# Performance work log

Measured on AMD Instinct MI355X. Metric: run time of the kernel, lower is better.

Reference implementation:

```python
import jax, jax.numpy as jnp
from jax import lax

D_MODEL = 2048
BATCH = 1
SEQ = 8192
DEPTH = 2

GRID_W = 64
CTX_LEN = 256
HEAD_DIM = 128
N_Q_HEADS = D_MODEL // HEAD_DIM
N_KV_HEADS = N_Q_HEADS // 4
GQA_GROUP = N_Q_HEADS // N_KV_HEADS
WINDOW = 128
BLOCK = 128
ROPE_AXIS_DIM = HEAD_DIM // 2
ROPE_PAIRS = ROPE_AXIS_DIM // 2
ROPE_BASE = 10000.0
POOL_WINDOWS = (2, 4, 8, 16)
POOL_WIDTH = D_MODEL // 2
POOL_GROUP = POOL_WIDTH // len(POOL_WINDOWS)
CONV_WIDTH = D_MODEL // 2
N_BRANCHES = 3
D_FF = 256 * ((8 * D_MODEL // 3 + 255) // 256)
N_MODS = 9
EPS = 1e-6
NEG_INF = -1e30

ATTN_WIDTH = N_Q_HEADS * HEAD_DIM
KV_WIDTH = N_KV_HEADS * HEAD_DIM
Q_OFF = 0
K_OFF = Q_OFF + ATTN_WIDTH
V_OFF = K_OFF + KV_WIDTH
POOL_OFF = V_OFF + KV_WIDTH
CB_OFF = POOL_OFF + POOL_WIDTH
CC_OFF = CB_OFF + CONV_WIDTH
CX_OFF = CC_OFF + CONV_WIDTH
GATE_OFF = CX_OFF + CONV_WIDTH
IN_COLS = GATE_OFF + N_BRANCHES * D_MODEL


def rms_norm(x, g):
    xf = x.astype(jnp.float32)
    y = xf * lax.rsqrt(jnp.mean(xf * xf, axis=-1, keepdims=True) + EPS)
    return (y * g.astype(jnp.float32)).astype(x.dtype)


def modulate(xn, shift, scale):
    return xn * (1 + scale) + shift


def swiglu(x, wi, wo):
    g, u = jnp.split(x @ wi, 2, axis=-1)
    return (jax.nn.silu(g) * u) @ wo


def axial_rope_tables(L):
    rows = L // GRID_W
    r = jnp.repeat(jnp.arange(rows, dtype=jnp.float32), GRID_W)
    col = jnp.tile(jnp.arange(GRID_W, dtype=jnp.float32), rows)
    inv = ROPE_BASE ** (-jnp.arange(ROPE_PAIRS, dtype=jnp.float32) / ROPE_PAIRS)
    ang = jnp.stack([r[:, None] * inv, col[:, None] * inv], axis=1)
    return jnp.cos(ang), jnp.sin(ang)


def apply_axial_rope(t, cos, sin):
    B, L, H, _ = t.shape
    tt = t.reshape(B, L, H, 2, ROPE_AXIS_DIM)
    t1, t2 = tt[..., :ROPE_PAIRS], tt[..., ROPE_PAIRS:]
    c = cos[None, :, None].astype(t.dtype)
    s = sin[None, :, None].astype(t.dtype)
    out = jnp.concatenate([t1 * c - t2 * s, t2 * c + t1 * s], axis=-1)
    return out.reshape(B, L, H, HEAD_DIM)


def windowed_attention(q, k, v, kc, vc, sink):
    B, L = q.shape[0], q.shape[1]
    nb = L // BLOCK
    qb = q.reshape(B, nb, BLOCK, N_KV_HEADS, GQA_GROUP, HEAD_DIM)

    def band(t):
        tb = t.reshape(B, nb, BLOCK, N_KV_HEADS, HEAD_DIM)
        tp = jnp.pad(tb, ((0, 0), (1, 1), (0, 0), (0, 0), (0, 0)))
        return jnp.concatenate([tp[:, :-2], tp[:, 1:-1], tp[:, 2:]], axis=2)

    kb, vb = band(k), band(v)
    scale = HEAD_DIM ** -0.5
    s_loc = jnp.einsum('bnqhgd,bnshd->bnhgqs', qb, kb).astype(jnp.float32) * scale
    s_ctx = jnp.einsum('bnqhgd,bchd->bnhgqc', qb, kc).astype(jnp.float32) * scale
    blk = jnp.arange(nb)[:, None, None]
    qpos = blk * BLOCK + jnp.arange(BLOCK)[None, :, None]
    kpos = (blk - 1) * BLOCK + jnp.arange(3 * BLOCK)[None, None, :]
    valid = (jnp.abs(kpos - qpos) <= WINDOW) & (kpos >= 0) & (kpos < L)
    s_loc = jnp.where(valid[None, :, None, None], s_loc, NEG_INF)
    s_sink = jnp.broadcast_to(
        sink.astype(jnp.float32).reshape(1, 1, N_KV_HEADS, GQA_GROUP, 1, 1), s_loc.shape[:-1] + (1,))
    p = jax.nn.softmax(jnp.concatenate([s_loc, s_ctx, s_sink], axis=-1), axis=-1)
    n_loc = 3 * BLOCK
    p_loc = p[..., :n_loc].astype(v.dtype)
    p_ctx = p[..., n_loc:n_loc + kc.shape[1]].astype(v.dtype)
    o = (jnp.einsum('bnhgqs,bnshd->bnqhgd', p_loc, vb)
         + jnp.einsum('bnhgqc,bchd->bnqhgd', p_ctx, vc))
    return o.reshape(B, L, ATTN_WIDTH)


def context_attention(q, k, v, sink):
    B, Lc = q.shape[0], q.shape[1]
    qg = q.reshape(B, Lc, N_KV_HEADS, GQA_GROUP, HEAD_DIM)
    s = jnp.einsum('bqhgd,bkhd->bhgqk', qg, k).astype(jnp.float32) * (HEAD_DIM ** -0.5)
    s_sink = jnp.broadcast_to(
        sink.astype(jnp.float32).reshape(1, N_KV_HEADS, GQA_GROUP, 1, 1), s.shape[:-1] + (1,))
    p = jax.nn.softmax(jnp.concatenate([s, s_sink], axis=-1), axis=-1)[..., :-1].astype(v.dtype)
    o = jnp.einsum('bhgqk,bkhd->bqhgd', p, v)
    return o.reshape(B, Lc, ATTN_WIDTH)


def multiscale_pool(u, pool_w, pool_scale):
    B, L, _ = u.shape
    uf = u.astype(jnp.float32)
    cs = jnp.concatenate([jnp.zeros((B, 1, POOL_WIDTH), jnp.float32), jnp.cumsum(uf, axis=1)], axis=1)
    t = jnp.arange(L)
    means = []
    for gi, w in enumerate(POOL_WINDOWS):
        lo = jnp.clip(t - w // 2, 0, L - 1)
        hi = jnp.clip(t + (w - w // 2) - 1, 0, L - 1)
        seg = cs[:, :, gi * POOL_GROUP:(gi + 1) * POOL_GROUP]
        cnt = (hi - lo + 1).astype(jnp.float32)[None, :, None]
        means.append((seg[:, hi + 1] - seg[:, lo]) / cnt)
    y = (jnp.concatenate(means, axis=-1) - uf).astype(u.dtype)
    y = jnp.einsum('blgc,gcd->blgd', y.reshape(B, L, len(POOL_WINDOWS), POOL_GROUP), pool_w)
    return y.reshape(B, L, POOL_WIDTH) * pool_scale


def short_conv(v, w):
    vp = jnp.pad(v, ((0, 0), (1, 1), (0, 0)))
    return vp[:, :-2] * w[0] + vp[:, 1:-1] * w[1] + vp[:, 2:] * w[2]


def parallel_merge(p, attn_o, pool_w, pool_scale, conv_w, w_attn_out, w_pool_out, w_conv_out, w_o):
    y_attn = attn_o @ w_attn_out
    y_pool = multiscale_pool(p[..., POOL_OFF:CB_OFF], pool_w, pool_scale) @ w_pool_out
    b_gate = p[..., CB_OFF:CC_OFF]
    c_gate = p[..., CC_OFF:CX_OFF]
    xv = p[..., CX_OFF:GATE_OFF]
    y_conv = (b_gate * short_conv(c_gate * xv, conv_w)) @ w_conv_out
    g = jax.nn.sigmoid(p[..., GATE_OFF:IN_COLS].astype(jnp.float32)).astype(p.dtype)
    g = g.reshape(p.shape[:-1] + (N_BRANCHES, D_MODEL))
    merged = g[..., 0, :] * y_attn + g[..., 1, :] * y_pool + g[..., 2, :] * y_conv
    return merged @ w_o


def setup_inputs(seed: int = 0) -> dict:
    key = jax.random.key(seed)
    ks = jax.random.split(key, 24)

    def dense(k, shape, fan_in, gain=1.0):
        return jax.random.normal(k, shape, jnp.float32) * (gain * fan_in ** -0.5)

    def near_one(k, shape, s):
        return 1.0 + s * jax.random.normal(k, shape, jnp.float32)

    D, F = D_MODEL, D_FF
    return {
        "x": jax.random.normal(ks[0], (BATCH, SEQ, D), jnp.float32),
        "c": jax.random.normal(ks[1], (BATCH, D), jnp.float32),
        "ctx": jax.random.normal(ks[2], (BATCH, CTX_LEN, D), jnp.float32),
        "c_ctx": jax.random.normal(ks[3], (D,), jnp.float32),
        "w_ada": dense(ks[4], (DEPTH, D, N_MODS * D), D, 0.5),
        "b_ada": 0.01 * jax.random.normal(ks[5], (DEPTH, N_MODS * D), jnp.float32),
        "norm_g": near_one(ks[6], (DEPTH, 3, D), 0.05),
        "ffn1_wi": dense(ks[7], (DEPTH, D, 2 * F), D),
        "ffn1_wo": dense(ks[8], (DEPTH, F, D), F),
        "w_in": dense(ks[9], (DEPTH, D, IN_COLS), D),
        "attn_sink": 0.5 * jax.random.normal(ks[10], (DEPTH, N_Q_HEADS), jnp.float32),
        "pool_w": dense(ks[11], (DEPTH, len(POOL_WINDOWS), POOL_GROUP, POOL_GROUP), POOL_GROUP),
        "pool_scale": near_one(ks[12], (DEPTH, POOL_WIDTH), 0.1),
        "conv_w": dense(ks[13], (DEPTH, 3, CONV_WIDTH), 3),
        "w_attn_out": dense(ks[14], (DEPTH, ATTN_WIDTH, D), ATTN_WIDTH),
        "w_pool_out": dense(ks[15], (DEPTH, POOL_WIDTH, D), POOL_WIDTH),
        "w_conv_out": dense(ks[16], (DEPTH, CONV_WIDTH, D), CONV_WIDTH),
        "w_o": dense(ks[17], (DEPTH, D, D), D),
        "ffn2_wi": dense(ks[18], (DEPTH, D, 2 * F), D),
        "ffn2_wo": dense(ks[19], (DEPTH, F, D), F),
        "final_g": near_one(ks[20], (D,), 0.05),
    }


def reference(x, c, ctx, c_ctx, w_ada, b_ada, norm_g, ffn1_wi, ffn1_wo, w_in, attn_sink, pool_w,
              pool_scale, conv_w, w_attn_out, w_pool_out, w_conv_out, w_o, ffn2_wi, ffn2_wo, final_g):
    B, L, D = x.shape
    Lc = ctx.shape[1]
    cos, sin = axial_rope_tables(L)
    h, hc = x, ctx
    for l in range(DEPTH):
        last = l == DEPTH - 1
        m = (jax.nn.silu(c) @ w_ada[l] + b_ada[l]).reshape(B, N_MODS, 1, D)
        mc = (jax.nn.silu(c_ctx) @ w_ada[l] + b_ada[l]).reshape(N_MODS, 1, 1, D)

        h = h + 0.5 * m[:, 2] * swiglu(
            modulate(rms_norm(h, norm_g[l, 0]), m[:, 0], m[:, 1]), ffn1_wi[l], ffn1_wo[l])
        hc = hc + 0.5 * mc[2] * swiglu(
            modulate(rms_norm(hc, norm_g[l, 0]), mc[0], mc[1]), ffn1_wi[l], ffn1_wo[l])

        xn = modulate(rms_norm(h, norm_g[l, 1]), m[:, 3], m[:, 4])
        xc = modulate(rms_norm(hc, norm_g[l, 1]), mc[3], mc[4])
        if last:
            kv_c = xc @ w_in[l][:, K_OFF:POOL_OFF]
        else:
            pc = xc @ w_in[l]
            kv_c = pc[..., K_OFF:POOL_OFF]
        kc = kv_c[..., :KV_WIDTH].reshape(B, Lc, N_KV_HEADS, HEAD_DIM)
        vc = kv_c[..., KV_WIDTH:].reshape(B, Lc, N_KV_HEADS, HEAD_DIM)

        p = xn @ w_in[l]
        q = apply_axial_rope(p[..., Q_OFF:K_OFF].reshape(B, L, N_Q_HEADS, HEAD_DIM), cos, sin)
        k = apply_axial_rope(p[..., K_OFF:V_OFF].reshape(B, L, N_KV_HEADS, HEAD_DIM), cos, sin)
        v = p[..., V_OFF:POOL_OFF].reshape(B, L, N_KV_HEADS, HEAD_DIM)
        attn = windowed_attention(q, k, v, kc, vc, attn_sink[l])
        h = h + m[:, 5] * parallel_merge(p, attn, pool_w[l], pool_scale[l], conv_w[l],
                                         w_attn_out[l], w_pool_out[l], w_conv_out[l], w_o[l])
        if not last:
            qc = pc[..., Q_OFF:K_OFF].reshape(B, Lc, N_Q_HEADS, HEAD_DIM)
            attn_c = context_attention(qc, kc, vc, attn_sink[l])
            hc = hc + mc[5] * parallel_merge(pc, attn_c, pool_w[l], pool_scale[l], conv_w[l],
                                             w_attn_out[l], w_pool_out[l], w_conv_out[l], w_o[l])

        h = h + 0.5 * m[:, 8] * swiglu(
            modulate(rms_norm(h, norm_g[l, 2]), m[:, 6], m[:, 7]), ffn2_wi[l], ffn2_wo[l])
        if not last:
            hc = hc + 0.5 * mc[8] * swiglu(
                modulate(rms_norm(hc, norm_g[l, 2]), mc[6], mc[7]), ffn2_wi[l], ffn2_wo[l])
    return rms_norm(h, final_g)
```

## Files before the change

kernel.hip:

```cpp
#include <hip/hip_runtime.h>
#include <cstdio>
#include <cstdint>
namespace pg8 {
#define PG8_LAS __attribute__((address_space(3)))
typedef unsigned short bf16_t;
typedef short bf16x8 __attribute__((ext_vector_type(8)));
typedef float f32x4 __attribute__((ext_vector_type(4)));
typedef unsigned u32x4 __attribute__((ext_vector_type(4)));
constexpr int BM = 256, BK = 64, HALF = 128, HTB = HALF * BK * 2  , STAGE_BYTES = 8 * HTB, NXCD = 8, WGM = 8;

__host__ __device__ __forceinline__ int lds_byte(int r, int c) { const int st = (r >> 4) * 2 + (c >> 5), rr = r & 15, cc = c & 31, ob = rr * 64 + cc * 2; return st * 1024 + (ob ^ (((ob >> 9) & 1) << 5)); }
__host__ __device__ __forceinline__ void stage_rc(int b, int& R, int& C) { const int st = b / 1024, sb = b % 1024, swz = sb ^ (((sb >> 9) & 1) << 5); R = (st >> 1) * 16 + swz / 64; C = (st & 1) * 32 + (swz % 64) / 2; }
__host__ __device__ __forceinline__ int perm32(int rho) { const int n = rho >> 4, i = rho & 15; return 8 * (i >> 2) + 4 * n + (i & 3); }

struct Unit { int pm, pn, seg; };
struct Gemm { const bf16_t* A; const bf16_t* Bt; int K; };

struct StaticOrder {
    int nM, nN, nwg, G, c, ntk;
    __host__ __device__ void init(int M, int N, int K, int G_, int c_) { nM = M / BM; nN = N / BM; nwg = nM * nN; G = G_; c = c_; ntk = K / BK; }
    __device__ __forceinline__ int koff(const Unit&) const { return 0; }
    __device__ __forceinline__ int nt(const Unit&) const { return ntk; }
    __host__ __device__ bool next(int i, Unit& u) const {
        const long L = (long)i * G + c; if (L >= nwg) return false;
// ... 433 lines not shown
constexpr size_t WS_XN = 484 * MiB;
constexpr size_t WS_ACT = 517 * MiB;
constexpr size_t WS_P = 608 * MiB;
constexpr size_t WS_ACAT = 823 * MiB;
constexpr size_t WS_Y3 = 889 * MiB;
constexpr size_t WS_MRG = 988 * MiB;
constexpr size_t WS_C = 1021 * MiB;
constexpr size_t WS_END = 1087 * MiB;
static_assert((size_t)MALL * NIN * 2 <= 215 * MiB && (size_t)MALL * FF * 2 <= 91 * MiB && (size_t)MALL * D * 4 <= 66 * MiB && (size_t)MALL * D * 2 <= 33 * MiB, "d_ws map");
constexpr int CW_Q = 1024;
constexpr int CW_BAR = 4096;

constexpr int RING_OFF = 0, RING_BYTES = 131072;
constexpr int LDSCTL_OFF = RING_BYTES, MISC_OFF = LDSCTL_OFF + 320;
constexpr int LDS_BYTES = 147456;

#define GAS __attribute__((address_space(1)))
#define LAS __attribute__((address_space(3)))
typedef unsigned short bf16;
typedef unsigned v4u __attribute__((ext_vector_type(4)));
typedef unsigned v2u __attribute__((ext_vector_type(2)));
typedef float f32x4 __attribute__((ext_vector_type(4)));
typedef float f32x2 __attribute__((ext_vector_type(2)));
typedef GAS unsigned gu32;
#define RLX_AGENT __ATOMIC_RELAXED, __HIP_MEMORY_SCOPE_AGENT
#define LDS_WAIT() asm volatile("s_waitcnt lgkmcnt(0)" ::: "memory")
#define VM_WAIT() asm volatile("s_waitcnt vmcnt(0)" ::: "memory")
__device__ __forceinline__ unsigned f2bf(float f) { unsigned u = __builtin_bit_cast(unsigned, f); return (u + 0x7fffu + ((u >> 16) & 1u)) >> 16; }
__device__ __forceinline__ unsigned pk2(float lo, float hi) { return f2bf(lo) | (f2bf(hi) << 16); }
__device__ __forceinline__ float bflo(unsigned w) { return __builtin_bit_cast(float, w << 16); }
__device__ __forceinline__ float bfhi(unsigned w) { return __builtin_bit_cast(float, w & 0xffff0000u); }
__device__ __forceinline__ float bf2f(bf16 b) { return __builtin_bit_cast(float, (unsigned)b << 16); }
__device__ __forceinline__ float sigmoidf_(float x) { return 1.0f / (1.0f + __expf(-x)); }
__device__ __forceinline__ float siluf_(float x) { return x / (1.0f + __expf(-x)); }

#define XB_TMO      128
#define XB_XCNT(j)  (256  + 64 * (j))
#define XB_XSUB(j)  (1280 + 64 * (j))
#define XB_XGEN(j)  (2304 + 64 * (j))
#define XB_TOP      3328
#define XB_TOPGEN   3392
#define XCD_BAR_WORDS 3456
#define XB_SPIN_CAP (1u << 18)

__device__ __forceinline__ unsigned xb_ld(unsigned* p)              { return __hip_atomic_load(p, __ATOMIC_RELAXED, __HIP_MEMORY_SCOPE_AGENT); }
__device__ __forceinline__ unsigned xb_add(unsigned* p, unsigned v) { return __hip_atomic_fetch_add(p, v, __ATOMIC_RELAXED, __HIP_MEMORY_SCOPE_AGENT); }
__device__ __forceinline__ unsigned xb_xcc_id() { return (unsigned)__builtin_amdgcn_s_getreg((3 << 11) | 20) & 0xFu; }
#define XB_SPIN(cond, bar) do { unsigned _sp = 0; while (cond) { __builtin_amdgcn_s_sleep(1); \
    if ((++_sp & 255u) == 0u) { if (xb_ld(&(bar)[XB_TMO])) break; if (_sp > XB_SPIN_CAP) { atomicAdd(&(bar)[XB_TMO], 1u); break; } } } } while (0)

struct XcdBarrier {
    unsigned* bar; unsigned x;
    volatile LAS unsigned* st;
};

__device__ __forceinline__ XcdBarrier xcd_barrier_post(unsigned* bar, volatile LAS unsigned* st, int tid) {
    XcdBarrier b; b.bar = bar; b.x = xb_xcc_id(); b.st = st;
    if (tid == 0) (void)xb_add(&bar[XB_XCNT(b.x)], 1u);
    return b;
}
__device__ __forceinline__ void xcd_barrier_complete(unsigned* bar, unsigned x, unsigned& nloc, unsigned& nx) {
    const unsigned G = gridDim.x * gridDim.y * gridDim.z;
    unsigned sum, cnt, mine, sp = 0u;
    for (;;) {
        sum = 0u; cnt = 0u; mine = 0u;
#pragma unroll
        for (unsigned j = 0; j < 16; ++j) { const unsigned c = xb_ld(&bar[XB_XCNT(j)]); sum += c; cnt += (c > 0u) ? 1u : 0u; mine = (j == x) ? c : mine; }
        if (sum == G) break;
        __builtin_amdgcn_s_sleep(1);
        if ((++sp & 255u) == 0u) { if (xb_ld(&bar[XB_TMO])) break; if (sp > XB_SPIN_CAP) { atomicAdd(&bar[XB_TMO], 1u); break; } }
    }
    nloc = mine > 0u ? mine : 1u; nx = cnt > 0u ? cnt : 1u;
}

__device__ __forceinline__ void xcd_barrier(const XcdBarrier& b, int tid) {
    asm volatile("s_waitcnt vmcnt(0)" ::: "memory");
    __syncthreads();
    if (tid == 0) {
        unsigned* bar = b.bar;
        __builtin_amdgcn_s_waitcnt(0);
        unsigned nloc = b.st[0], nx = b.st[1];
        if (nloc == 0u) { xcd_barrier_complete(bar, b.x, nloc, nx); b.st[0] = nloc; b.st[1] = nx; }
        const unsigned old = xb_add(&bar[XB_XSUB(b.x)], 1u);
        const unsigned gen = old / nloc;
        if (old + 1u == (gen + 1u) * nloc) {
            __builtin_amdgcn_fence(__ATOMIC_RELEASE, "agent");
            asm volatile("s_waitcnt vmcnt(0)" ::: "memory");
            const unsigned og = xb_add(&bar[XB_TOP], 1u);
            const unsigned tg = og / nx;
            if (og + 1u == (tg + 1u) * nx) xb_add(&bar[XB_TOPGEN], 1u);
            else XB_SPIN(xb_ld(&bar[XB_TOPGEN]) == tg, bar);
            __builtin_amdgcn_fence(__ATOMIC_ACQUIRE, "agent");
            xb_add(&bar[XB_XGEN(b.x)], 1u);
            asm volatile("s_waitcnt vmcnt(0)" ::: "memory");
        } else {
            XB_SPIN(xb_ld(&bar[XB_XGEN(b.x)]) == gen, bar);
            __builtin_amdgcn_fence(__ATOMIC_ACQUIRE, "agent");
            asm volatile("s_waitcnt vmcnt(0)" ::: "memory");
        }
    }
    __syncthreads();
}


struct Args { const float* in[21]; float* out; unsigned char* ws; int ph_lo, ph_hi; };
struct Frame {
    LAS unsigned char* lds;
    volatile LAS unsigned* MISC;
    gu32* ctl;
    int tid, wave;
    int vcu, G;
    float* out;
    unsigned char* ws;
};
__device__ __forceinline__ float wave_sum(float v, int lane) {
#pragma unroll
    for (int o = 1; o < 64; o <<= 1) v += __builtin_bit_cast(float, __builtin_amdgcn_ds_bpermute((lane ^ o) << 2, __builtin_bit_cast(int, v)));
    return v;
}
__constant__ float ROPE_INV[32] = {1.f, 0.749894261f, 0.562341332f, 0.421696514f, 0.316227764f, 0.237137377f, 0.177827939f, 0.133352131f, 0.100000001f, 0.0749894157f, 0.0562341325f, 0.0421696529f,
    0.0316227749f, 0.0237137377f, 0.0177827943f, 0.0133352149f, 0.00999999978f, 0.00749894185f, 0.00562341325f, 0.00421696482f, 0.00316227763f, 0.00237137359f, 0.00177827943f, 0.00133352145f,
    0.00100000005f, 0.000749894243f, 0.000562341302f, 0.000421696517f, 0.000316227757f, 0.00023713737f, 0.00017782794f, 0.00013335215f};

template <int MODE> __device__ __forceinline__ int rowmap(int n) {
    if (MODE == 1) { const int bj = n >= FF ? 1 : 0, j = n - bj * FF; return (j >> 7) * 256 + bj * 128 + (j & 127); }
    if (MODE == 2) { if (n >= 2560) return n; const int h = n >> 7, d = n & 127, axis = d >> 6, nn = (d >> 5) & 1, pi = d & 31, wc = axis * 2 + (pi >> 4), fq = (pi >> 2) & 3, i = pi & 3; return h * 128 + 32 * wc + 8 * fq + 4 * nn + i; }
    return n;
}
template <int MODE>
__device__ __forceinline__ void xpose_item(const float* W, int N, bf16* WT, int ldk, int koff, LAS float* scr, int item, int lane) {
    const int nblk = N / 32, kb = item / nblk, nb = item % nblk, k0 = 64 * kb, n0 = 32 * nb;
#pragma unroll 8
    for (int i = 0; i < 32; ++i) { const int kk = 2 * i + (lane >> 5); scr[kk * 33 + (lane & 31)] = W[(size_t)(k0 + kk) * N + n0 + (lane & 31)]; }
    LDS_WAIT(); asm volatile("" ::: "memory");
    const int c = lane & 7;
#pragma unroll
    for (int j = 0; j < 4; ++j) { const int n = (lane >> 3) + 8 * j; const LAS float* s = scr + (8 * c) * 33 + n;
        v4u o; o.x = pk2(s[0 * 33], s[1 * 33]); o.y = pk2(s[2 * 33], s[3 * 33]); o.z = pk2(s[4 * 33], s[5 * 33]); o.w = pk2(s[6 * 33], s[7 * 33]);
        *(GAS v4u*)(WT + (size_t)rowmap<MODE>(n0 + n) * ldk + koff + k0 + 8 * c) = o; }
    LDS_WAIT(); asm volatile("" ::: "memory");
}
__device__ __forceinline__ void sincos_d(double a, float& c, float& s) {
    const double TWO_PI = 6.283185307179586476925, HALF_PI = 1.570796326794896619231;
    const double n = __builtin_rint(a * (1.0 / TWO_PI)); double r = a - n * TWO_PI;
    const double q = __builtin_rint(r * (1.0 / HALF_PI)); const double y = r - q * HALF_PI, y2 = y * y;
    const double sy = y * (1.0 - y2 / 6.0 * (1.0 - y2 / 20.0 * (1.0 - y2 / 42.0 * (1.0 - y2 / 72.0 * (1.0 - y2 / 110.0 * (1.0 - y2 / 156.0 * (1.0 - y2 / 210.0)))))));
    const double cy = 1.0 - y2 / 2.0 * (1.0 - y2 / 12.0 * (1.0 - y2 / 30.0 * (1.0 - y2 / 56.0 * (1.0 - y2 / 90.0 * (1.0 - y2 / 132.0 * (1.0 - y2 / 182.0))))));
    const int qi = ((int)q) & 3;
    const double cc = (qi == 0) ? cy : (qi == 1) ? -sy : (qi == 2) ? -cy : sy;
    const double ss = (qi == 0) ? sy : (qi == 1) ? cy : (qi == 2) ? -sy : -cy;
    c = (float)cc; s = (float)ss;
}

struct CvtJob { const float* src; bf16* dst; int N, ldk, koff, mode, nitems; };
__device__ __forceinline__ CvtJob cvt_job(const Args& A, unsigned char* ws, int jg) {
    const int l = jg >> 3, j = jg & 7; unsigned char* wl = ws + WS_W + (size_t)l * W_LAYER; CvtJob J;
    switch (j) {
    case 0: J = CvtJob{A.in[7] + (size_t)l * D * 2 * FF, (bf16*)(wl + W_WI1), 2 * FF, D, 0, 1, (D / 64) * (2 * FF / 32)}; break;
    case 1: J = CvtJob{A.in[8] + (size_t)l * FF * D, (bf16*)(wl + W_WO1), D, FF, 0, 0, (FF / 64) * (D / 32)}; break;
    case 2: J = CvtJob{A.in[9] + (size_t)l * D * NIN, (bf16*)(wl + W_WIN), NIN, D, 0, 2, (D / 64) * (NIN / 32)}; break;
    case 3: J = CvtJob{A.in[14] + (size_t)l * D * D, (bf16*)(wl + W_WMRG), D, KCAT, 0, 0, (D / 64) * (D / 32)}; break;
    case 4: J = CvtJob{A.in[16] + (size_t)l * 1024 * D, (bf16*)(wl + W_WMRG), D, KCAT, 3072, 0, (1024 / 64) * (D / 32)}; break;
    case 5: J = CvtJob{A.in[17] + (size_t)l * D * D, (bf16*)(wl + W_WOUT), D, D, 0, 0, (D / 64) * (D / 32)}; break;
    case 6: J = CvtJob{A.in[18] + (size_t)l * D * 2 * FF, (bf16*)(wl + W_WI2), 2 * FF, D, 0, 1, (D / 64) * (2 * FF / 32)}; break;
    default: J = CvtJob{A.in[19] + (size_t)l * FF * D, (bf16*)(wl + W_WO2), D, FF, 0, 0, (FF / 64) * (D / 32)}; break;
    }
    return J;
}
__device__ __forceinline__ int rowmap_rt(int mode, int n) { return mode == 1 ? rowmap<1>(n) : (mode == 2 ? rowmap<2>(n) : n); }
struct CvtItem { const float* src; bf16* dst; int N, ldk, mode; bool ok; };
__device__ __forceinline__ CvtItem cvt_decode(const Args& A, unsigned char* ws, int j0, int j1, int it) {
    CvtItem I; I.ok = false; I.src = nullptr; I.dst = nullptr; I.N = 0; I.ldk = 0; I.mode = 0;
    for (int jg = j0; jg < j1; ++jg) { const CvtJob J = cvt_job(A, ws, jg);
        if (it < J.nitems) { const int nblk = J.N >> 5, kb = it / nblk, nb = it - kb * nblk; I.src = J.src + (size_t)(64 * kb) * J.N + 32 * nb; I.dst = J.dst + J.koff + 64 * kb; I.N = J.N; I.ldk = J.ldk; I.mode = J.mode | ((32 * nb) << 2); I.ok = true; break; }
        it -= J.nitems; }
    return I;
}
__device__ __forceinline__ void cvt_load(const CvtItem& I, f32x4 (&v)[8], int lane) {
    const float* p = I.src + (size_t)(lane >> 3) * I.N + 4 * (lane & 7);
#pragma unroll
    for (int i = 0; i < 8; ++i) v[i] = *(const GAS f32x4*)(p + (size_t)(8 * i) * I.N);
}
__device__ __forceinline__ void cvt_store(const CvtItem& I, const f32x4 (&v)[8], LAS float* scr, int lane) {
    const int kk0 = lane >> 3, n4 = 4 * (lane & 7);
#pragma unroll
    for (int i = 0; i < 8; ++i) { LAS float* s = scr + (kk0 + 8 * i) * 33 + n4; s[0] = v[i].x; s[1] = v[i].y; s[2] = v[i].z; s[3] = v[i].w; }
    LDS_WAIT(); asm volatile("" ::: "memory");
    const int c = lane & 7, n0 = I.mode >> 2, mode = I.mode & 3;
#pragma unroll
    for (int j = 0; j < 4; ++j) { const int n = (lane >> 3) + 8 * j; const LAS float* s = scr + (8 * c) * 33 + n;
        v4u o; o.x = pk2(s[0 * 33], s[1 * 33]); o.y = pk2(s[2 * 33], s[3 * 33]); o.z = pk2(s[4 * 33], s[5 * 33]); o.w = pk2(s[6 * 33], s[7 * 33]);
        *(GAS v4u*)(I.dst + (size_t)rowmap_rt(mode, n0 + n) * I.ldk + 8 * c) = o; }
    LDS_WAIT(); asm volatile("" ::: "memory");
}
__device__ __forceinline__ void convert_jobs(Frame& F, const Args& A, int j0, int j1, gu32* qword) {
    int total = 0; for (int jg = j0; jg < j1; ++jg) total += cvt_job(A, F.ws, jg).nitems;
    LAS float* scr = (LAS float*)(F.lds + F.wave * 8704);
    const int lane = F.tid & 63;
    int base = 0, left = 0;
    auto grab = [&]() { unsigned b = 0; if (lane == 0) b = __hip_atomic_fetch_add(qword, 4u, RLX_AGENT); base = __builtin_amdgcn_readfirstlane((int)b); left = 4; };
    grab();
    f32x4 va[8], vb[8];
    CvtItem cur = cvt_decode(A, F.ws, j0, j1, base < total ? base : 0); cur.ok = cur.ok && (base < total);
    if (cur.ok) cvt_load(cur, va, lane);
    while (cur.ok) {
        ++base; --left; if (left == 0) grab();
        CvtItem nxt = cvt_decode(A, F.ws, j0, j1, base < total ? base : 0); nxt.ok = nxt.ok && (base < total);
        if (nxt.ok) cvt_load(nxt, vb, lane);
        cvt_store(cur, va, scr, lane);
        cur = nxt;
#pragma unroll
        for (int i = 0; i < 8; ++i) va[i] = vb[i];
    }
}
__device__ __forceinline__ void p0_prologue(Frame& F, const Args& A) {
    const int gw = F.vcu * NWAVES + F.wave, NGW = F.G * NWAVES;
    const int gtid = F.vcu * 512 + F.tid, NGT = F.G * 512;
    {
        LAS float* sil = (LAS float*)(F.lds + 69632);
        LAS float* red = (LAS float*)(F.lds + 86016);
        const float* c = A.in[1]; const float* cc = A.in[3]; const float* w_ada = A.in[4]; const float* b_ada = A.in[5];
        float* mods = (float*)(F.ws + WS_MODS);
        for (int i = F.tid; i < 2048; i += 512) { sil[i] = siluf_(c[i]); sil[2048 + i] = siluf_(cc[i]); }
        __syncthreads();
        for (int it = F.vcu; it < 2 * 72; it += F.G) {
            const int l = it / 72, nb = it % 72, n0 = nb * 256 + 4 * (F.tid & 63);
            f32x4 a0 = {0.f, 0.f, 0.f, 0.f}, a1 = {0.f, 0.f, 0.f, 0.f};
            const float* wp = w_ada + (size_t)l * 2048 * 18432 + n0;
#pragma unroll 8
            for (int k = F.wave; k < 2048; k += 8) { const f32x4 wv = *(const GAS f32x4*)(wp + (size_t)k * 18432); const float s0 = sil[k], s1 = sil[2048 + k]; a0 += wv * s0; a1 += wv * s1; }
            *(LAS f32x4*)(red + (F.wave * 2 + 0) * 256 + 4 * (F.tid & 63)) = a0; *(LAS f32x4*)(red + (F.wave * 2 + 1) * 256 + 4 * (F.tid & 63)) = a1;
            __syncthreads();
            { const int v = F.tid >> 8, col = F.tid & 255; float s = 0.f;
#pragma unroll
              for (int w = 0; w < 8; ++w) s += red[(w * 2 + v) * 256 + col];
              mods[(size_t)(l * 2 + v) * 18432 + nb * 256 + col] = s + b_ada[l * 18432 + nb * 256 + col]; }
            __syncthreads();
        }
    }
    { f32x2* tab = (f32x2*)(F.ws + WS_ROPE);
      for (int i = gtid; i < 128 * 32; i += NGT) { const int pos = i >> 5, pi = i & 31; const float ang = (float)pos * ROPE_INV[pi]; float c, s; sincos_d((double)ang, c, s); tab[i] = (f32x2){c, s}; } }
    { const GAS f32x4* x4 = (const GAS f32x4*)A.in[0]; const GAS f32x4* c4 = (const GAS f32x4*)A.in[2]; GAS f32x4* h4 = (GAS f32x4*)(F.ws + WS_H);
      for (int i = gtid; i < L * D / 4; i += NGT) h4[i] = x4[i];
      for (int i = gtid; i < LC * D / 4; i += NGT) h4[L * D / 4 + i] = c4[i]; }
    for (int it = gw; it < 2 * 4 * 32 * 32; it += NGW) {
        const int dblk = it & 31, c8 = (it >> 5) & 31, g = (it >> 10) & 3, l = it >> 12;
        const int d = dblk * 64 + (F.tid & 63);
        const float* pw = A.in[11] + ((size_t)(l * 4 + g) * 256 + c8 * 8) * 256;
        const float* sc = A.in[12] + l * 1024 + g * 256;
        const float* wpo = A.in[15] + ((size_t)l * 1024 + g * 256) * 2048 + d;
        float acc[8];
#pragma unroll
        for (int i = 0; i < 8; ++i) acc[i] = 0.f;
#pragma unroll 4
        for (int j = 0; j < 256; ++j) { const float t = sc[j] * wpo[(size_t)j * 2048];
#pragma unroll
            for (int i = 0; i < 8; ++i) acc[i] += pw[i * 256 + j] * t; }
        bf16* wt = (bf16*)(F.ws + WS_W + (size_t)l * W_LAYER + W_WMRG);
        v4u o; o.x = pk2(acc[0], acc[1]); o.y = pk2(acc[2], acc[3]); o.z = pk2(acc[4], acc[5]); o.w = pk2(acc[6], acc[7]);
        *(GAS v4u*)(wt + (size_t)d * KCAT + 2048 + g * 256 + c8 * 8) = o;
    }
    __syncthreads();
    convert_jobs(F, A, 0, 1, F.ctl + CW_Q + 0 * 64);
}

template <bool FINAL>
__device__ __forceinline__ void norm_phase(Frame& F, int l, const float* gnorm, int shift_idx, int scale_idx) {
    LAS float* TA = (LAS float*)(F.lds);
    LAS float* TB = TA + 4096;
    const float* mods = (const float*)(F.ws + WS_MODS);
    for (int i = F.tid; i < 4096; i += 512) { const int v = i >> 11, col = i & 2047; const float* mv = mods + (size_t)(l * 2 + v) * 18432;
        if (FINAL) { TA[i] = gnorm[col]; TB[i] = 0.f; } else { TA[i] = gnorm[col] * (1.0f + mv[scale_idx * 2048 + col]); TB[i] = mv[shift_idx * 2048 + col]; } }
    __syncthreads();
    const int gw = F.vcu * NWAVES + F.wave, NGW = F.G * NWAVES;
    const float* H = (const float*)(F.ws + WS_H); bf16* XN = (bf16*)(F.ws + WS_XN);
    const int nrows = FINAL ? L : MALL;
    for (int r = gw; r < nrows; r += NGW) {
        const int v = (r >= L) ? 1 : 0;
        const GAS f32x4* hr = (const GAS f32x4*)(H + (size_t)r * D) + (F.tid & 63);
        f32x4 x[8];
#pragma unroll
        for (int j = 0; j < 8; ++j) x[j] = hr[64 * j];
        float ss = 0.f;
#pragma unroll
        for (int j = 0; j < 8; ++j) ss += (x[j].x * x[j].x + x[j].y * x[j].y) + (x[j].z * x[j].z + x[j].w * x[j].w);
        const float rstd = 1.0f / sqrtf(wave_sum(ss, (F.tid & 63)) * (1.0f / D) + EPS);
        if (FINAL) { GAS f32x4* o = (GAS f32x4*)(F.out + (size_t)r * D) + (F.tid & 63);
#pragma unroll
            for (int j = 0; j < 8; ++j) { const f32x4 av = *(LAS f32x4*)(TA + 4 * (F.tid & 63) + 256 * j); o[64 * j] = x[j] * rstd * av; } }
        else { GAS v2u* o = (GAS v2u*)(XN + (size_t)r * D) + (F.tid & 63);
#pragma unroll
            for (int j = 0; j < 8; ++j) { const f32x4 av = *(LAS f32x4*)(TA + v * 2048 + 4 * (F.tid & 63) + 256 * j), bv = *(LAS f32x4*)(TB + v * 2048 + 4 * (F.tid & 63) + 256 * j);
                const f32x4 y = x[j] * rstd * av + bv; v2u w; w.x = pk2(y.x, y.y); w.y = pk2(y.z, y.w); o[64 * j] = w; } }
    }
    __syncthreads();
}

__device__ __forceinline__ void prep_phase(Frame& F, const float* conv_w) {
    const bf16* P = (const bf16*)(F.ws + WS_P); bf16* ACAT = (bf16*)(F.ws + WS_ACAT);
    const int gtid = F.vcu * 512 + F.tid, NGT = F.G * 512;
    for (int i = gtid; i < MALL * 128; i += NGT) { const int r = i >> 7, c = (i & 127) * 8, g = c >> 8, w = 2 << g;
        const int s0 = (r >= L) ? L : 0, sl = (r >= L) ? LC : L, tt0 = r - s0;
        int lo = tt0 - (w >> 1); lo = lo < 0 ? 0 : lo; int hi = tt0 + (w - (w >> 1)) - 1; hi = hi > sl - 1 ? sl - 1 : hi;
        float acc[8];
#pragma unroll
        for (int k = 0; k < 8; ++k) acc[k] = 0.f;
        for (int tt = lo; tt <= hi; ++tt) { const v4u u = *(const GAS v4u*)(P + (size_t)(s0 + tt) * NIN + POOL_OFF + c);
#pragma unroll
            for (int k = 0; k < 4; ++k) { acc[2 * k] += bflo(u[k]); acc[2 * k + 1] += bfhi(u[k]); } }
        const float inv = 1.0f / (float)(hi - lo + 1); const v4u u = *(const GAS v4u*)(P + (size_t)r * NIN + POOL_OFF + c); v4u o;
#pragma unroll
        for (int k = 0; k < 4; ++k) o[k] = pk2(acc[2 * k] * inv - bflo(u[k]), acc[2 * k + 1] * inv - bfhi(u[k]));
        *(GAS v4u*)(ACAT + (size_t)r * KCAT + 2048 + c) = o; }
    const float* cw = conv_w;
    for (int i = gtid; i < MALL * 128; i += NGT) { const int r = i >> 7, c = (i & 127) * 8;
        const int s0 = (r >= L) ? L : 0, sl = (r >= L) ? LC : L, tt0 = r - s0;
        float cx[3][8];
#pragma unroll
        for (int dt = 0; dt < 3; ++dt) { const int tt = tt0 + dt - 1;
            if (tt >= 0 && tt < sl) { const bf16* pr = P + (size_t)(s0 + tt) * NIN; const v4u cg = *(const GAS v4u*)(pr + CC_OFF + c), xv = *(const GAS v4u*)(pr + CX_OFF + c);
#pragma unroll
                for (int k = 0; k < 4; ++k) { cx[dt][2 * k] = bflo(cg[k]) * bflo(xv[k]); cx[dt][2 * k + 1] = bfhi(cg[k]) * bfhi(xv[k]); } }
            else {
#pragma unroll
                for (int k = 0; k < 8; ++k) cx[dt][k] = 0.f; } }
        const v4u bg = *(const GAS v4u*)(P + (size_t)r * NIN + CB_OFF + c); float y[8];
#pragma unroll
        for (int k = 0; k < 8; ++k) y[k] = cx[0][k] * cw[c + k] + cx[1][k] * cw[1024 + c + k] + cx[2][k] * cw[2048 + c + k];
        v4u o;
#pragma unroll
        for (int k = 0; k < 4; ++k) o[k] = pk2(bflo(bg[k]) * y[2 * k], bfhi(bg[k]) * y[2 * k + 1]);
        *(GAS v4u*)(ACAT + (size_t)r * KCAT + 3072 + c) = o; }
}

typedef short s16x8 __attribute__((ext_vector_type(8)));
typedef float f32x16 __attribute__((ext_vector_type(16)));
__device__ __forceinline__ f32x4 mini_tile(const bf16* A, int lda, const bf16* Bt, int ldb, int k0, int klen, int r0, int c0, LAS float* red, int tid) {
    const int wave = __builtin_amdgcn_readfirstlane(tid >> 6), lane = tid & 63, r32 = lane & 31, hi = lane >> 5;
    const int kw = klen >> 3, kb = k0 + wave * kw;
    const bf16* ap = A + (size_t)(r0 + r32) * lda + kb + 8 * hi; const bf16* b0p = Bt + (size_t)(c0 + r32) * ldb + kb + 8 * hi; const bf16* b1p = b0p + (size_t)32 * ldb;
    f32x16 acc0 = {}, acc1 = {};
#pragma unroll 4
    for (int k = 0; k < kw; k += 16) { const s16x8 a = *(const GAS s16x8*)(ap + k), b0 = *(const GAS s16x8*)(b0p + k), b1 = *(const GAS s16x8*)(b1p + k);
        acc0 = __builtin_amdgcn_mfma_f32_32x32x16_bf16(a, b0, acc0, 0, 0, 0); acc1 = __builtin_amdgcn_mfma_f32_32x32x16_bf16(a, b1, acc1, 0, 0, 0); }
#pragma unroll
    for (int r = 0; r < 16; ++r) { const int row = (r & 3) + 8 * (r >> 2) + 4 * hi; red[(wave * 32 + row) * 64 + r32] = acc0[r]; red[(wave * 32 + row) * 64 + 32 + r32] = acc1[r]; }
    __syncthreads();
    const int row = tid >> 4, c4 = (tid & 15) * 4; f32x4 s = {0.f, 0.f, 0.f, 0.f};
#pragma unroll
    for (int w = 0; w < 8; ++w) s += *(LAS f32x4*)(red + (w * 32 + row) * 64 + c4);
    __syncthreads();
    return s;
}
__device__ __forceinline__ void ctx_resid(Frame& F, const bf16* A, int lda, const bf16* Bt, int K, const float* gate, float gs) {
    float* H = (float*)(F.ws + WS_H);
    for (int mt = F.vcu; mt < 256; mt += F.G) { const int r0 = (mt >> 5) * 32, c0 = (mt & 31) * 64;
        const f32x4 v = mini_tile(A + (size_t)L * lda, lda, Bt, K, 0, K, r0, c0, (LAS float*)F.lds, F.tid);
        const int row = L + r0 + (F.tid >> 4), col = c0 + 4 * (F.tid & 15);
        f32x4* p = (f32x4*)(H + (size_t)row * D + col); *p = *p + *(const f32x4*)(gate + col) * gs * v; }
}
__device__ __forceinline__ void ctx_merge(Frame& F, const bf16* Bt) {
    const bf16* ACAT = (const bf16*)(F.ws + WS_ACAT); const bf16* P = (const bf16*)(F.ws + WS_P); bf16* MRG = (bf16*)(F.ws + WS_MRG);
    for (int mt = F.vcu; mt < 256; mt += F.G) { const int r0 = (mt >> 5) * 32, c0 = (mt & 31) * 64;
        const int row = L + r0 + (F.tid >> 4), col = c0 + 4 * (F.tid & 15); f32x4 s = {0.f, 0.f, 0.f, 0.f};
#pragma unroll
        for (int sg = 0; sg < 3; ++sg) { const int k0 = sg == 0 ? 0 : (sg == 1 ? 2048 : 3072), kl = sg == 0 ? 2048 : 1024;
// ... 108 lines not shown
```

Before: 4.337 ms.

## Convert fp32 weights to bf16 in workgroup-wide 256x128 tiles

```diff
diff --git a/kernel.hip b/kernel.hip
--- a/kernel.hip
+++ b/kernel.hip
@@ -609,66 +609,76 @@
     c = (float)cc; s = (float)ss;
 }
 
-struct CvtJob { const float* src; bf16* dst; int N, ldk, koff, mode, nitems; };
+struct CvtJob { const float* src; bf16* dst; int N, ldk, koff, mode, nblocks; };
 __device__ __forceinline__ CvtJob cvt_job(const Args& A, unsigned char* ws, int jg) {
     const int l = jg >> 3, j = jg & 7; unsigned char* wl = ws + WS_W + (size_t)l * W_LAYER; CvtJob J;
     switch (j) {
-    case 0: J = CvtJob{A.in[7] + (size_t)l * D * 2 * FF, (bf16*)(wl + W_WI1), 2 * FF, D, 0, 1, (D / 64) * (2 * FF / 32)}; break;
-    case 1: J = CvtJob{A.in[8] + (size_t)l * FF * D, (bf16*)(wl + W_WO1), D, FF, 0, 0, (FF / 64) * (D / 32)}; break;
-    case 2: J = CvtJob{A.in[9] + (size_t)l * D * NIN, (bf16*)(wl + W_WIN), NIN, D, 0, 2, (D / 64) * (NIN / 32)}; break;
-    case 3: J = CvtJob{A.in[14] + (size_t)l * D * D, (bf16*)(wl + W_WMRG), D, KCAT, 0, 0, (D / 64) * (D / 32)}; break;
-    case 4: J = CvtJob{A.in[16] + (size_t)l * 1024 * D, (bf16*)(wl + W_WMRG), D, KCAT, 3072, 0, (1024 / 64) * (D / 32)}; break;
-    case 5: J = CvtJob{A.in[17] + (size_t)l * D * D, (bf16*)(wl + W_WOUT), D, D, 0, 0, (D / 64) * (D / 32)}; break;
-    case 6: J = CvtJob{A.in[18] + (size_t)l * D * 2 * FF, (bf16*)(wl + W_WI2), 2 * FF, D, 0, 1, (D / 64) * (2 * FF / 32)}; break;
-    default: J = CvtJob{A.in[19] + (size_t)l * FF * D, (bf16*)(wl + W_WO2), D, FF, 0, 0, (FF / 64) * (D / 32)}; break;
+    case 0: J = CvtJob{A.in[7] + (size_t)l * D * 2 * FF, (bf16*)(wl + W_WI1), 2 * FF, D, 0, 1, (D / 256) * (2 * FF / 128)}; break;
+    case 1: J = CvtJob{A.in[8] + (size_t)l * FF * D, (bf16*)(wl + W_WO1), D, FF, 0, 0, (FF / 256) * (D / 128)}; break;
+    case 2: J = CvtJob{A.in[9] + (size_t)l * D * NIN, (bf16*)(wl + W_WIN), NIN, D, 0, 2, (D / 256) * (NIN / 128)}; break;
+    case 3: J = CvtJob{A.in[14] + (size_t)l * D * D, (bf16*)(wl + W_WMRG), D, KCAT, 0, 0, (D / 256) * (D / 128)}; break;
+    case 4: J = CvtJob{A.in[16] + (size_t)l * 1024 * D, (bf16*)(wl + W_WMRG), D, KCAT, 3072, 0, (1024 / 256) * (D / 128)}; break;
+    case 5: J = CvtJob{A.in[17] + (size_t)l * D * D, (bf16*)(wl + W_WOUT), D, D, 0, 0, (D / 256) * (D / 128)}; break;
+    case 6: J = CvtJob{A.in[18] + (size_t)l * D * 2 * FF, (bf16*)(wl + W_WI2), 2 * FF, D, 0, 1, (D / 256) * (2 * FF / 128)}; break;
+    default: J = CvtJob{A.in[19] + (size_t)l * FF * D, (bf16*)(wl + W_WO2), D, FF, 0, 0, (FF / 256) * (D / 128)}; break;
     }
     return J;
 }
 __device__ __forceinline__ int rowmap_rt(int mode, int n) { return mode == 1 ? rowmap<1>(n) : (mode == 2 ? rowmap<2>(n) : n); }
-struct CvtItem { const float* src; bf16* dst; int N, ldk, mode; bool ok; };
-__device__ __forceinline__ CvtItem cvt_decode(const Args& A, unsigned char* ws, int j0, int j1, int it) {
-    CvtItem I; I.ok = false; I.src = nullptr; I.dst = nullptr; I.N = 0; I.ldk = 0; I.mode = 0;
+struct CvtBlk { const float* src; bf16* dst; int N, ldk, mode, n0; bool ok; };
+__device__ __forceinline__ CvtBlk cvt_decode(const Args& A, unsigned char* ws, int j0, int j1, int b) {
+    CvtBlk I; I.ok = false; I.src = nullptr; I.dst = nullptr; I.N = 0; I.ldk = 0; I.mode = 0; I.n0 = 0;
     for (int jg = j0; jg < j1; ++jg) { const CvtJob J = cvt_job(A, ws, jg);
-        if (it < J.nitems) { const int nblk = J.N >> 5, kb = it / nblk, nb = it - kb * nblk; I.src = J.src + (size_t)(64 * kb) * J.N + 32 * nb; I.dst = J.dst + J.koff + 64 * kb; I.N = J.N; I.ldk = J.ldk; I.mode = J.mode | ((32 * nb) << 2); I.ok = true; break; }
-        it -= J.nitems; }
+        if (b < J.nblocks) { const int nblk = J.N >> 7, kb = b / nblk, nb = b - kb * nblk; I.src = J.src + (size_t)(256 * kb) * J.N + 128 * nb; I.dst = J.dst + J.koff + 256 * kb; I.N = J.N; I.ldk = J.ldk; I.mode = J.mode; I.n0 = 128 * nb; I.ok = true; break; }
+        b -= J.nblocks; }
     return I;
 }
-__device__ __forceinline__ void cvt_load(const CvtItem& I, f32x4 (&v)[8], int lane) {
-    const float* p = I.src + (size_t)(lane >> 3) * I.N + 4 * (lane & 7);
-#pragma unroll
-    for (int i = 0; i < 8; ++i) v[i] = *(const GAS f32x4*)(p + (size_t)(8 * i) * I.N);
-}
-__device__ __forceinline__ void cvt_store(const CvtItem& I, const f32x4 (&v)[8], LAS float* scr, int lane) {
-    const int kk0 = lane >> 3, n4 = 4 * (lane & 7);
-#pragma unroll
-    for (int i = 0; i < 8; ++i) { LAS float* s = scr + (kk0 + 8 * i) * 33 + n4; s[0] = v[i].x; s[1] = v[i].y; s[2] = v[i].z; s[3] = v[i].w; }
-    LDS_WAIT(); asm volatile("" ::: "memory");
-    const int c = lane & 7, n0 = I.mode >> 2, mode = I.mode & 3;
-#pragma unroll
-    for (int j = 0; j < 4; ++j) { const int n = (lane >> 3) + 8 * j; const LAS float* s = scr + (8 * c) * 33 + n;
-        v4u o; o.x = pk2(s[0 * 33], s[1 * 33]); o.y = pk2(s[2 * 33], s[3 * 33]); o.z = pk2(s[4 * 33], s[5 * 33]); o.w = pk2(s[6 * 33], s[7 * 33]);
-        *(GAS v4u*)(I.dst + (size_t)rowmap_rt(mode, n0 + n) * I.ldk + 8 * c) = o; }
-    LDS_WAIT(); asm volatile("" ::: "memory");
+constexpr int CVT_PITCH = 528;
+__device__ __forceinline__ void cvt_load(const CvtBlk& I, f32x4 (&v)[16], int tid) {
+    const float* p = I.src + (size_t)(8 * (tid >> 5)) * I.N + 4 * (tid & 31);
+#pragma unroll
+    for (int g = 0; g < 2; ++g)
+#pragma unroll
+        for (int j = 0; j < 8; ++j) v[g * 8 + j] = *(const GAS f32x4*)(p + (size_t)(128 * g + j) * I.N);
+}
+__device__ __forceinline__ void cvt_to_lds(const f32x4 (&v)[16], LAS unsigned char* tile, int tid) {
+    const int n4 = tid & 31, kr = tid >> 5;
+#pragma unroll
+    for (int g = 0; g < 2; ++g)
+#pragma unroll
+        for (int e = 0; e < 4; ++e) { v4u o; o.x = pg8::cvt_pk_bf16(v[g * 8 + 0][e], v[g * 8 + 1][e]); o.y = pg8::cvt_pk_bf16(v[g * 8 + 2][e], v[g * 8 + 3][e]);
+            o.z = pg8::cvt_pk_bf16(v[g * 8 + 4][e], v[g * 8 + 5][e]); o.w = pg8::cvt_pk_bf16(v[g * 8 + 6][e], v[g * 8 + 7][e]);
+            *(LAS v4u*)(tile + (4 * n4 + e) * CVT_PITCH + (kr + 16 * g) * 16) = o; }
+}
+__device__ __forceinline__ void cvt_from_lds(const CvtBlk& I, LAS unsigned char* tile, int tid) {
+    const int kg = tid & 31, nsub = tid >> 5;
+#pragma unroll
+    for (int i = 0; i < 8; ++i) { const int n = 16 * i + nsub; const v4u o = *(LAS v4u*)(tile + n * CVT_PITCH + kg * 16);
+        *(GAS v4u*)(I.dst + (size_t)rowmap_rt(I.mode, I.n0 + n) * I.ldk + 8 * kg) = o; }
 }
 __device__ __forceinline__ void convert_jobs(Frame& F, const Args& A, int j0, int j1, gu32* qword) {
-    int total = 0; for (int jg = j0; jg < j1; ++jg) total += cvt_job(A, F.ws, jg).nitems;
-    LAS float* scr = (LAS float*)(F.lds + F.wave * 8704);
-    const int lane = F.tid & 63;
-    int base = 0, left = 0;
-    auto grab = [&]() { unsigned b = 0; if (lane == 0) b = __hip_atomic_fetch_add(qword, 4u, RLX_AGENT); base = __builtin_amdgcn_readfirstlane((int)b); left = 4; };
-    grab();
-    f32x4 va[8], vb[8];
-    CvtItem cur = cvt_decode(A, F.ws, j0, j1, base < total ? base : 0); cur.ok = cur.ok && (base < total);
-    if (cur.ok) cvt_load(cur, va, lane);
+    int total = 0; for (int jg = j0; jg < j1; ++jg) total += cvt_job(A, F.ws, jg).nblocks;
+    LAS unsigned char* tile = F.lds;
+    if (F.tid == 0) F.MISC[12] = __hip_atomic_fetch_add(qword, 1u, RLX_AGENT);
+    __syncthreads();
+    int b = (int)F.MISC[12], par = 1;
+    CvtBlk cur = cvt_decode(A, F.ws, j0, j1, b < total ? b : 0); cur.ok = cur.ok && (b < total);
+    f32x4 va[16], vb[16];
+    if (cur.ok) cvt_load(cur, va, F.tid);
     while (cur.ok) {
-        ++base; --left; if (left == 0) grab();
-        CvtItem nxt = cvt_decode(A, F.ws, j0, j1, base < total ? base : 0); nxt.ok = nxt.ok && (base < total);
-        if (nxt.ok) cvt_load(nxt, vb, lane);
-        cvt_store(cur, va, scr, lane);
+        if (F.tid == 0) F.MISC[12 + par] = __hip_atomic_fetch_add(qword, 1u, RLX_AGENT);
+        cvt_to_lds(va, tile, F.tid);
+        __syncthreads();
+        b = (int)F.MISC[12 + par]; par ^= 1;
+        CvtBlk nxt = cvt_decode(A, F.ws, j0, j1, b < total ? b : 0); nxt.ok = nxt.ok && (b < total);
+        if (nxt.ok) cvt_load(nxt, vb, F.tid);
+        cvt_from_lds(cur, tile, F.tid);
+        __syncthreads();
         cur = nxt;
 #pragma unroll
-        for (int i = 0; i < 8; ++i) va[i] = vb[i];
-    }
+        for (int i = 0; i < 16; ++i) va[i] = vb[i];
+    }
+    __syncthreads();
 }
 __device__ __forceinline__ void p0_prologue(Frame& F, const Args& A) {
     const int gw = F.vcu * NWAVES + F.wave, NGW = F.G * NWAVES;
```

New measurement: 4.230 ms. 2.5% less time.
